# Kernel optimization log

Hardware: AMD Instinct MI355X
Metric: run time of the kernel (lower is better)

Reference implementation:

```python
"""Hybrid YOCO-style decoder trunk: short gated convolution layers followed by
multi-head latent attention (MLA) layers that all read ONE shared compressed K/V.

Inputs:
  x          (BATCH, SEQ, D_MODEL) float32 residual stream
  positions  (BATCH, SEQ) int32 token positions (rotary phase)
  + all learned parameters (per-layer params stacked on a leading layer axis)
Output:
  (BATCH, SEQ, D_MODEL) final-RMSNormed residual stream after DEPTH layers.

Layer pattern (DEPTH=4): [conv+ffn, conv+ffn] -> shared MLA K/V from stream ->
[mla+ffn, mla+ffn]; every mixer is causal.
"""
import jax, jax.numpy as jnp
from jax import lax

D_MODEL = 1024
BATCH = 16
SEQ = 2048
DEPTH = 4

N_CONV_LAYERS = DEPTH // 2
N_MLA_LAYERS = DEPTH - N_CONV_LAYERS
CONV_WIDTH = 3
V_HEAD_DIM = 128
N_HEADS = D_MODEL // V_HEAD_DIM
QK_NOPE_DIM = 128
QK_ROPE_DIM = 64
KV_LORA_RANK = D_MODEL // 4
Q_LORA_RANK = 3 * D_MODEL // 8
D_FF = -(-8 * D_MODEL // (3 * 256)) * 256
ROPE_THETA = 10000.0
RMS_EPS = 1e-6
Q_BLOCK = 128


def rms_norm(x, g):
    xf = x.astype(jnp.float32)
    y = xf * lax.rsqrt(jnp.mean(xf * xf, axis=-1, keepdims=True) + RMS_EPS)
    return (y * g.astype(jnp.float32)).astype(x.dtype)


def rope_tables(positions):
    inv_freq = ROPE_THETA ** (-jnp.arange(0, QK_ROPE_DIM, 2, dtype=jnp.float32) / QK_ROPE_DIM)
    ang = positions.astype(jnp.float32)[..., None] * inv_freq
    return jnp.cos(ang), jnp.sin(ang)


def apply_rope(x, cos, sin):
    cos = cos.astype(x.dtype)
    sin = sin.astype(x.dtype)
    x1, x2 = jnp.split(x, 2, axis=-1)
    return jnp.concatenate([x1 * cos - x2 * sin, x1 * sin + x2 * cos], axis=-1)


def short_conv_mixer(h, w_in, conv_w, w_out):
    s = h.shape[1]
    u = h @ w_in
    gate_b, gate_c, val = jnp.split(u, 3, axis=-1)
    z = gate_c * val
    zp = jnp.pad(z, ((0, 0), (CONV_WIDTH - 1, 0), (0, 0)))
    conv = sum(conv_w[k] * zp[:, k:k + s] for k in range(CONV_WIDTH))
    return (gate_b * conv) @ w_out


def swiglu_ffn(h, w13, w2):
    g, u = jnp.split(h @ w13, 2, axis=-1)
    return (jax.nn.silu(g) * u) @ w2


def shared_mla_kv(h, kv_norm_g, w_dkv, kv_latent_norm_g, w_ukv, cos, sin):
    b, s, _ = h.shape
    hn = rms_norm(h, kv_norm_g)
    ckv = hn @ w_dkv
    c_lat = rms_norm(ckv[..., :KV_LORA_RANK], kv_latent_norm_g)
    k_pe = apply_rope(ckv[..., KV_LORA_RANK:], cos, sin)
    kv = (c_lat @ w_ukv).reshape(b, s, N_HEADS, QK_NOPE_DIM + V_HEAD_DIM)
    k_nope, v = kv[..., :QK_NOPE_DIM], kv[..., QK_NOPE_DIM:]
    return k_nope, k_pe, v


def causal_block_attention(q_nope, q_pe, k_nope, k_pe, v):
    b, s = q_nope.shape[:2]
    nb = s // Q_BLOCK
    qn = q_nope.reshape(b, nb, Q_BLOCK, N_HEADS, QK_NOPE_DIM).transpose(1, 0, 2, 3, 4)
    qr = q_pe.reshape(b, nb, Q_BLOCK, N_HEADS, QK_ROPE_DIM).transpose(1, 0, 2, 3, 4)
    starts = jnp.arange(nb, dtype=jnp.int32) * Q_BLOCK
    k_idx = jnp.arange(s, dtype=jnp.int32)
    scale = (QK_NOPE_DIM + QK_ROPE_DIM) ** -0.5
    neg = jnp.finfo(jnp.float32).min

    def one_block(args):
        qn_b, qr_b, start = args
        sc = (jnp.einsum('bqhd,bkhd->bhqk', qn_b, k_nope)
              + jnp.einsum('bqhr,bkr->bhqk', qr_b, k_pe))
        sc = sc.astype(jnp.float32) * scale
        q_idx = start + jnp.arange(Q_BLOCK, dtype=jnp.int32)
        mask = k_idx[None, :] <= q_idx[:, None]
        p = jax.nn.softmax(jnp.where(mask, sc, neg), axis=-1).astype(v.dtype)
        return jnp.einsum('bhqk,bkhd->bqhd', p, v)

    out = lax.map(one_block, (qn, qr, starts))
    return out.transpose(1, 0, 2, 3, 4).reshape(b, s, N_HEADS, V_HEAD_DIM)


def mla_mixer(h, w_dq, q_norm_g, w_uq, w_o, k_nope, k_pe, v, cos_h, sin_h):
    b, s, _ = h.shape
    cq = rms_norm(h @ w_dq, q_norm_g)
    q = (cq @ w_uq).reshape(b, s, N_HEADS, QK_NOPE_DIM + QK_ROPE_DIM)
    q_nope = q[..., :QK_NOPE_DIM]
    q_pe = apply_rope(q[..., QK_NOPE_DIM:], cos_h, sin_h)
    attn = causal_block_attention(q_nope, q_pe, k_nope, k_pe, v)
    return attn.reshape(b, s, N_HEADS * V_HEAD_DIM) @ w_o


def setup_inputs(seed: int = 0) -> dict:
    key = jax.random.key(seed)
    ks = iter(jax.random.split(key, 32))
    f32 = jnp.float32
    res_scale = (2 * DEPTH) ** -0.5

    def w(shape, fan_in, extra=1.0):
        return jax.random.normal(next(ks), shape, f32) * (fan_in ** -0.5) * extra

    def gain(shape):
        return 1.0 + 0.02 * jax.random.normal(next(ks), shape, f32)

    na, nm = N_CONV_LAYERS, N_MLA_LAYERS
    x = jax.random.normal(next(ks), (BATCH, SEQ, D_MODEL), f32)
    positions = jnp.broadcast_to(jnp.arange(SEQ, dtype=jnp.int32), (BATCH, SEQ))
    return {
        "x": x,
        "positions": positions,
        "conv_norm_g": gain((na, D_MODEL)),
        "conv_w_in": w((na, D_MODEL, 3 * D_MODEL), D_MODEL),
        "conv_w": w((na, CONV_WIDTH, D_MODEL), CONV_WIDTH),
        "conv_w_out": w((na, D_MODEL, D_MODEL), D_MODEL, res_scale),
        "conv_ffn_norm_g": gain((na, D_MODEL)),
        "conv_ffn_w13": w((na, D_MODEL, 2 * D_FF), D_MODEL),
        "conv_ffn_w2": w((na, D_FF, D_MODEL), D_FF, res_scale),
        "kv_norm_g": gain((D_MODEL,)),
        "w_dkv": w((D_MODEL, KV_LORA_RANK + QK_ROPE_DIM), D_MODEL),
        "kv_latent_norm_g": gain((KV_LORA_RANK,)),
        "w_ukv": w((KV_LORA_RANK, N_HEADS * (QK_NOPE_DIM + V_HEAD_DIM)), KV_LORA_RANK),
        "mla_norm_g": gain((nm, D_MODEL)),
        "mla_w_dq": w((nm, D_MODEL, Q_LORA_RANK), D_MODEL),
        "mla_q_norm_g": gain((nm, Q_LORA_RANK)),
        "mla_w_uq": w((nm, Q_LORA_RANK, N_HEADS * (QK_NOPE_DIM + QK_ROPE_DIM)), Q_LORA_RANK),
        "mla_w_o": w((nm, N_HEADS * V_HEAD_DIM, D_MODEL), N_HEADS * V_HEAD_DIM, res_scale),
        "mla_ffn_norm_g": gain((nm, D_MODEL)),
        "mla_ffn_w13": w((nm, D_MODEL, 2 * D_FF), D_MODEL),
        "mla_ffn_w2": w((nm, D_FF, D_MODEL), D_FF, res_scale),
        "final_norm_g": gain((D_MODEL,)),
    }


def reference(x, positions,
              conv_norm_g, conv_w_in, conv_w, conv_w_out,
              conv_ffn_norm_g, conv_ffn_w13, conv_ffn_w2,
              kv_norm_g, w_dkv, kv_latent_norm_g, w_ukv,
              mla_norm_g, mla_w_dq, mla_q_norm_g, mla_w_uq, mla_w_o,
              mla_ffn_norm_g, mla_ffn_w13, mla_ffn_w2,
              final_norm_g):
    cos, sin = rope_tables(positions)
    cos_h, sin_h = cos[:, :, None, :], sin[:, :, None, :]
    h = x
    k_nope = k_pe = v = None
    for i in range(DEPTH):
        if i < N_CONV_LAYERS:
            h = h + short_conv_mixer(rms_norm(h, conv_norm_g[i]), conv_w_in[i], conv_w[i], conv_w_out[i])
            h = h + swiglu_ffn(rms_norm(h, conv_ffn_norm_g[i]), conv_ffn_w13[i], conv_ffn_w2[i])
        else:
            if i == N_CONV_LAYERS:
                k_nope, k_pe, v = shared_mla_kv(h, kv_norm_g, w_dkv, kv_latent_norm_g, w_ukv, cos, sin)
            j = i - N_CONV_LAYERS
            h = h + mla_mixer(rms_norm(h, mla_norm_g[j]), mla_w_dq[j], mla_q_norm_g[j], mla_w_uq[j],
                              mla_w_o[j], k_nope, k_pe, v, cos_h, sin_h)
            h = h + swiglu_ffn(rms_norm(h, mla_ffn_norm_g[j]), mla_ffn_w13[j], mla_ffn_w2[j])
    return rms_norm(h, final_norm_g)
```

## Files before the change

kernel.hip:

```cpp
#include <hip/hip_runtime.h>
#include <hip/hip_cooperative_groups.h>
#include <cstdio>
#include <cstdint>
namespace cg = cooperative_groups;

constexpr int T_ = 32768, DM = 1024, SEQ = 2048, NBATCH = 16, NHEAD = 8, DFF = 2816;
constexpr float RMS_EPS = 1e-6f;
constexpr float QSCALE = 0.07216878364870322f * 1.4426950408889634f;

namespace pg8 {
#define PG8_LAS __attribute__((address_space(3)))
typedef unsigned short bf16_t;
typedef short bf16x8 __attribute__((ext_vector_type(8)));
typedef float f32x4 __attribute__((ext_vector_type(4)));
typedef unsigned u32x4 __attribute__((ext_vector_type(4)));
constexpr int BM = 256, BK = 64, HALF = 128, HTB = HALF * BK * 2  , STAGE_BYTES = 8 * HTB, NXCD = 8, WGM = 8;

__host__ __device__ __forceinline__ int lds_byte(int r, int c) { const int st = (r >> 4) * 2 + (c >> 5), rr = r & 15, cc = c & 31, ob = rr * 64 + cc * 2; return st * 1024 + (ob ^ (((ob >> 9) & 1) << 5)); }
__host__ __device__ __forceinline__ void stage_rc(int b, int& R, int& C) { const int st = b / 1024, sb = b % 1024, swz = sb ^ (((sb >> 9) & 1) << 5); R = (st >> 1) * 16 + swz / 64; C = (st & 1) * 32 + (swz % 64) / 2; }
__host__ __device__ __forceinline__ int perm32(int rho) { const int n = rho >> 4, i = rho & 15; return 8 * (i >> 2) + 4 * n + (i & 3); }

struct Unit { int pm, pn; };
struct Gemm { const bf16_t* A; const bf16_t* Bt; int M, N, K; };

// ... 83 lines not shown
                    for (int m = 0; m < 4; ++m) rc[ai * 64 + m * 16] = t[ai][m]; }
            cached_pm = u.pm; }
        if (u.pn < 8) {
            const int col = u.pn * 128 + wc * 32 + 8 * fq;
#pragma unroll
            for (int ai = 0; ai < 2; ++ai)
#pragma unroll
                for (int m = 0; m < 4; ++m) { const int row = row0 + ai * HALF + m * 16; const float r1 = rc[ai * 64 + m * 16], r2 = r1 * r1;
                    *(u32x4*)(Z + (size_t)row * 1024 + col) = pk8(acc[ai][0][m][0] * acc[ai][1][m][0] * r2, acc[ai][0][m][1] * acc[ai][1][m][1] * r2); }
        } else {
            const int q = u.pn - 8;
#pragma unroll
            for (int bj = 0; bj < 2; ++bj) { const int col = q * 256 + bj * HALF + wc * 32 + 8 * fq;
                const f32x4 w0a = *(const f32x4*)(cw + col), w0b = *(const f32x4*)(cw + col + 4), w1a = *(const f32x4*)(cw + 1024 + col), w1b = *(const f32x4*)(cw + 1024 + col + 4),
                            w2a = *(const f32x4*)(cw + 2048 + col), w2b = *(const f32x4*)(cw + 2048 + col + 4);
#pragma unroll
                for (int ai = 0; ai < 2; ++ai)
#pragma unroll
                    for (int mh = 0; mh < 2; ++mh) { u32x4 zq[2][3];
#pragma unroll
                        for (int mm = 0; mm < 2; ++mm) { const int row = row0 + ai * HALF + (2 * mh + mm) * 16; const unsigned bo = (unsigned)(row * 1024 + col) * 2u; const bool ok = (row & 255) >= 2;
                            zq[mm][0] = *(const u32x4*)((const char*)Z + bo); zq[mm][1] = *(const u32x4*)((const char*)Z + (ok ? bo - 2048u : bo)); zq[mm][2] = *(const u32x4*)((const char*)Z + (ok ? bo - 4096u : bo)); }
                        asm volatile("" ::: "memory");
#pragma unroll
                        for (int mm = 0; mm < 2; ++mm) { const int m = 2 * mh + mm, row = row0 + ai * HALF + m * 16; const float r = rc[ai * 64 + m * 16]; const unsigned bo = (unsigned)(row * 1024 + col) * 2u;
                            const f32x4 ga = acc[ai][bj][m][0] * r, gb = acc[ai][bj][m][1] * r;
                            if ((row & 255) < 2) *(u32x4*)((char*)GB + bo) = pk8(ga, gb);
                            else { f32x4 z0a, z0b, z1a, z1b, z2a, z2b; unpack8(zq[mm][0], z0a, z0b); unpack8(zq[mm][1], z1a, z1b); unpack8(zq[mm][2], z2a, z2b);
                                *(u32x4*)((char*)Y + bo) = pk8(ga * (w0a * z2a + w1a * z1a + w2a * z0a), gb * (w0b * z2b + w1b * z1b + w2b * z0b)); } } } }
        }
    }
};
template <bool F32BASE> struct EpiResid {
    static constexpr bool PERM = true, AFTER_DRAIN = false;
    const float* xbase; bf16_t* hb; float* ssq;
    __device__ __forceinline__ void operator()(AccRef acc, const Unit& u, int wr, int wc, int fr, int fq) const {
        const int row0 = u.pm * BM + wr * 64 + fr, col0 = u.pn * BM + wc * 32 + 8 * fq;
        if (F32BASE) {
#pragma unroll
            for (int ai = 0; ai < 2; ++ai)
#pragma unroll
                for (int mh = 0; mh < 2; ++mh) { f32x4 b[2][2][2];
#pragma unroll
                    for (int mm = 0; mm < 2; ++mm)
#pragma unroll
                        for (int bj = 0; bj < 2; ++bj) { const size_t off = (size_t)(row0 + ai * HALF + (2 * mh + mm) * 16) * 1024 + col0 + bj * HALF; b[mm][bj][0] = *(const f32x4*)(xbase + off); b[mm][bj][1] = *(const f32x4*)(xbase + off + 4); }
                    asm volatile("" ::: "memory");
#pragma unroll
                    for (int mm = 0; mm < 2; ++mm) { const int m = 2 * mh + mm, row = row0 + ai * HALF + m * 16; float s = 0.f;
#pragma unroll
                        for (int bj = 0; bj < 2; ++bj) { const size_t off = (size_t)row * 1024 + col0 + bj * HALF; const f32x4 o0 = b[mm][bj][0] + acc[ai][bj][m][0], o1 = b[mm][bj][1] + acc[ai][bj][m][1];
                            *(u32x4*)(hb + off) = pk8(o0, o1); s += dot4(o0) + dot4(o1); }
                        s += __shfl_xor(s, 16); s += __shfl_xor(s, 32);
                        if (fq == 0) ssq[(size_t)row * 16 + u.pn * 4 + wc] = s; } }
        } else {
#pragma unroll
            for (int ai = 0; ai < 2; ++ai) { u32x4 old[4][2];
#pragma unroll
                for (int m = 0; m < 4; ++m)
#pragma unroll
                    for (int bj = 0; bj < 2; ++bj) old[m][bj] = *(const u32x4*)(hb + (size_t)(row0 + ai * HALF + m * 16) * 1024 + col0 + bj * HALF);
                asm volatile("" ::: "memory");
#pragma unroll
                for (int m = 0; m < 4; ++m) { const int row = row0 + ai * HALF + m * 16; float s = 0.f;
#pragma unroll
                    for (int bj = 0; bj < 2; ++bj) { const size_t off = (size_t)row * 1024 + col0 + bj * HALF; f32x4 b0, b1; unpack8(old[m][bj], b0, b1);
                        const f32x4 o0 = b0 + acc[ai][bj][m][0], o1 = b1 + acc[ai][bj][m][1];
                        *(u32x4*)(hb + off) = pk8(o0, o1); s += dot4(o0) + dot4(o1); }
                    s += __shfl_xor(s, 16); s += __shfl_xor(s, 32);
                    if (fq == 0) ssq[(size_t)row * 16 + u.pn * 4 + wc] = s; } }
        }
    }
};
struct EpiSwiglu {
    static constexpr bool PERM = true, AFTER_DRAIN = false;
    const float* ssq; bf16_t* ACT; PG8_LAS float* rcache; int& cached_pm;
    __device__ __forceinline__ void operator()(AccRef acc, const Unit& u, int wr, int wc, int fr, int fq) const {
        const int row0 = u.pm * BM + wr * 64 + fr; PG8_LAS float* rc = rcache + (wr * 4 + wc) * 128 + fr;
        if (u.pm != cached_pm) { float t[2][4]; wave_rstd<16>(ssq, u.pm, wr, fq * 16 + fr, 1.0f / 1024.0f, t);
            if (fq == 0) {
#pragma unroll
                for (int ai = 0; ai < 2; ++ai)
#pragma unroll
                    for (int m = 0; m < 4; ++m) rc[ai * 64 + m * 16] = t[ai][m]; }
            cached_pm = u.pm; }
        float rs[2][4];
#pragma unroll
        for (int ai = 0; ai < 2; ++ai)
#pragma unroll
            for (int m = 0; m < 4; ++m) rs[ai][m] = rc[ai * 64 + m * 16];
#pragma unroll
        for (int ai = 0; ai < 2; ++ai)
#pragma unroll
            for (int m = 0; m < 4; ++m) { const int row = row0 + ai * HALF + m * 16; const float r = rs[ai][m], c = -1.4426950408889634f * r, ir2 = __builtin_amdgcn_rcpf(r * r); f32x4 a[2];
#pragma unroll
                for (int n = 0; n < 2; ++n) { const f32x4 x = acc[ai][0][m][n] * c, gu = acc[ai][0][m][n] * acc[ai][1][m][n];
#pragma unroll
                    for (int e = 0; e < 4; ++e) a[n][e] = gu[e] * __builtin_amdgcn_rcpf(__builtin_fmaf(__builtin_amdgcn_exp2f(x[e]), ir2, ir2)); }
                __builtin_nontemporal_store(pk8(a[0], a[1]), (u32x4*)((char*)ACT + (unsigned)((row * 2816 + u.pn * 128 + wc * 32 + 8 * fq) * 2))); }
    }
};
struct EpiDKVQ {
    static constexpr bool PERM = true, AFTER_DRAIN = false;
    const float* ssq; int pn_off; bf16_t* CLAT; float* ssql; bf16_t* KPE; const float* CS; bf16_t* CQ; float* ssqq;
    __device__ __forceinline__ void operator()(AccRef acc, const Unit& u, int wr, int wc, int fr, int fq) const {
        const int row0 = u.pm * BM + wr * 64 + fr, pn = u.pn + pn_off; float rs[2][4]; wave_rstd<16>(ssq, u.pm, wr, fq * 16 + fr, 1.0f / 1024.0f, rs);
#pragma unroll
        for (int ai = 0; ai < 2; ++ai)
#pragma unroll
            for (int m = 0; m < 4; ++m) { const int row = row0 + ai * HALF + m * 16; const float r = rs[ai][m];
                if (pn == 0) { float s = 0.f;
#pragma unroll
                    for (int bj = 0; bj < 2; ++bj) { const f32x4 a = acc[ai][bj][m][0] * r, b = acc[ai][bj][m][1] * r; s += dot4(a) + dot4(b);
                        *(u32x4*)(CLAT + (size_t)row * 256 + bj * HALF + wc * 32 + 8 * fq) = pk8(a, b); }
                    s += __shfl_xor(s, 16); s += __shfl_xor(s, 32);
                    if (fq == 0) ssql[(size_t)row * 4 + wc] = s;
                } else if (pn == 1) {
                    if (wc == 0) { f32x4 o1[2], o2[2];
#pragma unroll
                        for (int n = 0; n < 2; ++n) { const f32x4 x1 = acc[ai][0][m][n] * r, x2 = acc[ai][1][m][n] * r; const float* cs = CS + ((size_t)row * 32 + 8 * fq + 4 * n) * 2;
                            const f32x4 c01 = *(const f32x4*)cs, c23 = *(const f32x4*)(cs + 4);
                            const f32x4 co = {c01[0], c01[2], c23[0], c23[2]}, si = {c01[1], c01[3], c23[1], c23[3]};
                            o1[n] = x1 * co - x2 * si; o2[n] = x1 * si + x2 * co; }
                        *(u32x4*)(KPE + (size_t)row * 64 + 8 * fq) = pk8(o1[0], o1[1]); *(u32x4*)(KPE + (size_t)row * 64 + 32 + 8 * fq) = pk8(o2[0], o2[1]); }
                } else { const int t = pn - 2; float s = 0.f;
#pragma unroll
                    for (int bj = 0; bj < 2; ++bj) { const f32x4 a = acc[ai][bj][m][0] * r, b = acc[ai][bj][m][1] * r; s += dot4(a) + dot4(b);
                        if (t == 0 || bj == 0) *(u32x4*)(CQ + (size_t)row * 384 + t * 256 + bj * HALF + wc * 32 + 8 * fq) = pk8(a, b); }
                    s += __shfl_xor(s, 16); s += __shfl_xor(s, 32);
                    if (fq == 0) ssqq[(size_t)row * 8 + t * 4 + wc] = s; } }
    }
};
struct EpiRowScale {
    static constexpr bool PERM = true, AFTER_DRAIN = false;
    const float* ssql; bf16_t* O;
    __device__ __forceinline__ void operator()(AccRef acc, const Unit& u, int wr, int wc, int fr, int fq) const {
        const int row0 = u.pm * BM + wr * 64 + fr; float rr[2][4];
#pragma unroll
        for (int ai = 0; ai < 2; ++ai)
#pragma unroll
            for (int m = 0; m < 4; ++m) rr[ai][m] = rstd_of<4>(ssql, row0 + ai * HALF + m * 16, 1.0f / 256.0f);
        asm volatile("" ::: "memory");
#pragma unroll
        for (int ai = 0; ai < 2; ++ai)
#pragma unroll
            for (int m = 0; m < 4; ++m) { const int row = row0 + ai * HALF + m * 16; const float r = rr[ai][m];
#pragma unroll
                for (int bj = 0; bj < 2; ++bj) *(u32x4*)(O + (size_t)row * 1024 + u.pn * BM + bj * HALF + wc * 32 + 8 * fq) = pk8(acc[ai][bj][m][0] * r, acc[ai][bj][m][1] * r); }
    }
};
struct EpiVT {
    static constexpr bool PERM = true, AFTER_DRAIN = false;
    const float* ssql; bf16_t* VT;
    __device__ __forceinline__ void operator()(AccRef acc, const Unit& u, int wr, int wc, int fr, int fq) const {
        const int row0 = u.pm * BM + wr * 64 + fr;
#pragma unroll
        for (int bj = 0; bj < 2; ++bj) { const int c0 = u.pn * BM + bj * HALF + wc * 32 + 8 * fq; f32x4 r0, r1;
#pragma unroll
            for (int e = 0; e < 4; ++e) { r0[e] = rstd_of<4>(ssql, c0 + e, 1.0f / 256.0f); r1[e] = rstd_of<4>(ssql, c0 + 4 + e, 1.0f / 256.0f); }
            const int b = c0 >> 11, s = c0 & 2047;
#pragma unroll
            for (int ai = 0; ai < 2; ++ai)
#pragma unroll
                for (int m = 0; m < 4; ++m) { const int row = row0 + ai * HALF + m * 16;
                    *(u32x4*)(VT + ((size_t)b * 1024 + row) * 2048 + s) = pk8(acc[ai][bj][m][0] * r0, acc[ai][bj][m][1] * r1); } }
    }
};
struct EpiQ {
    static constexpr bool PERM = true, AFTER_DRAIN = false;
    const float* ssqq; const float* CS; bf16_t* Q; float qscale;
    __device__ __forceinline__ void operator()(AccRef acc, const Unit& u, int wr, int wc, int fr, int fq) const {
        const int row0 = u.pm * BM + wr * 64 + fr; float rs[2][4]; wave_rstd<8>(ssqq, u.pm, wr, fq * 16 + fr, 1.0f / 384.0f, rs);
#pragma unroll
        for (int ai = 0; ai < 2; ++ai)
#pragma unroll
            for (int m = 0; m < 4; ++m) { const int row = row0 + ai * HALF + m * 16; const float r = rs[ai][m] * qscale;
                if (u.pn < 4) {
#pragma unroll
                    for (int bj = 0; bj < 2; ++bj) *(u32x4*)(Q + (size_t)row * 1536 + (2 * u.pn + bj) * 192 + wc * 32 + 8 * fq) = pk8(acc[ai][bj][m][0] * r, acc[ai][bj][m][1] * r);
                } else { f32x4 o1[2], o2[2];
#pragma unroll
                    for (int n = 0; n < 2; ++n) { const f32x4 x1 = acc[ai][0][m][n] * r, x2 = acc[ai][1][m][n] * r; const float* cs = CS + ((size_t)row * 32 + 8 * fq + 4 * n) * 2;
                        const f32x4 c01 = *(const f32x4*)cs, c23 = *(const f32x4*)(cs + 4);
                        const f32x4 co = {c01[0], c01[2], c23[0], c23[2]}, si = {c01[1], c01[3], c23[1], c23[3]};
                        o1[n] = x1 * co - x2 * si; o2[n] = x1 * si + x2 * co; }
                    bf16_t* qp = Q + (size_t)row * 1536 + (4 * (u.pn - 4) + wc) * 192 + 128 + 8 * fq;
                    *(u32x4*)qp = pk8(o1[0], o1[1]); *(u32x4*)(qp + 32) = pk8(o2[0], o2[1]); } }
    }
};

template <class Epi, class Sched, bool ALIGN_EPI = false, bool SP2 = false>
__device__ __forceinline__ void gemm_phase(PG8_LAS unsigned char* lds, const Gemm g, const Sched& S, const Epi& E) {
    int tid_ = threadIdx.x; asm volatile("" : "+v"(tid_));
    const int tid = tid_, wid = __builtin_amdgcn_readfirstlane(tid >> 6), lane = tid & 63, wr = wid >> 2, wc = wid & 3, fr = lane & 15, fq = lane >> 4;
    const int K = g.K, nt = K / BK;
    unsigned voffA[2], voffB[2];
#pragma unroll
    for (int i = 0; i < 2; ++i) { int R, C; stage_rc(tid * 16 + i * 8192, R, C); const int Rb = Epi::PERM ? ((R & ~31) + perm32(R & 31)) : R;
        voffA[i] = (unsigned)(R * K + C) * 2u; voffB[i] = (unsigned)(Rb * K + C) * 2u; }
    const size_t kstep = (size_t)(BK * 2);
    const size_t hstep = (size_t)HALF * K * 2;
    const size_t tstep = 2 * hstep;
    const unsigned ldsw = (unsigned)wid * 1024u;
    const int aoff = lds_byte(wr * 64 + fr, fq * 8), boff = lds_byte(wc * 32 + fr, fq * 8);
#define PG8_SA(b, h) (((b) * 2 + (h)) * HTB)
#define PG8_SB(b, h) ((4 + (b) * 2 + (h)) * HTB)
#define PG8_STAGE(bufoff, gbase, voff) do { _Pragma("unroll") for (int _i = 0; _i < 2; ++_i) \
        __builtin_amdgcn_global_load_lds((const unsigned*)((const char*)(gbase) + (voff)[_i]), (PG8_LAS unsigned*)(lds + (bufoff) + ldsw + _i * 8192), 16, 0, 0); } while (0)
#define PG8_LDA(dst, b, h) do { _Pragma("unroll") for (int m = 0; m < 4; ++m) _Pragma("unroll") for (int k = 0; k < 2; ++k) dst[m][k] = *(const PG8_LAS bf16x8*)(lds + PG8_SA(b, h) + aoff + m * 2048 + k * 1024); } while (0)
#define PG8_LDB(dst, b, h) do { _Pragma("unroll") for (int n = 0; n < 2; ++n) _Pragma("unroll") for (int k = 0; k < 2; ++k) dst[n][k] = *(const PG8_LAS bf16x8*)(lds + PG8_SB(b, h) + boff + n * 2048 + k * 1024); } while (0)
#define PG8_MMA(ai, bj, At, Bt) do { __builtin_amdgcn_s_setprio(1); _Pragma("unroll") for (int m = 0; m < 4; ++m) _Pragma("unroll") for (int n = 0; n < 2; ++n) _Pragma("unroll") for (int k = 0; k < 2; ++k) \
        acc[ai][bj][m][n] = __builtin_amdgcn_mfma_f32_16x16x32_bf16(Bt[n][k], At[m][k], acc[ai][bj][m][n], 0, 0, 0); __builtin_amdgcn_s_setprio(0); } while (0)
#define PG8_WAIT_V(n) asm volatile("s_waitcnt vmcnt(" #n ")" ::: "memory")
#define PG8_WAIT_L(n) asm volatile("s_waitcnt lgkmcnt(" #n ")" ::: "memory")
#define PG8_BAR __builtin_amdgcn_s_barrier()
#define PG8_SCHED __builtin_amdgcn_sched_barrier(0)
    Unit cur, nxt; int ui = 0;
    if (!S.next(0, cur)) return;
    f32x4 acc[2][2][4][2];
#pragma unroll
    for (int a = 0; a < 2; ++a)
#pragma unroll
        for (int b = 0; b < 2; ++b)
#pragma unroll
            for (int m = 0; m < 4; ++m)
#pragma unroll
                for (int n = 0; n < 2; ++n) acc[a][b][m][n] = (f32x4){0.f, 0.f, 0.f, 0.f};
    bf16x8 At[4][2], B0[2][2], B1[2][2];
    const char* cA = (const char*)g.A + (size_t)cur.pm * tstep; const char* cB = (const char*)g.Bt + (size_t)cur.pn * tstep;
// ... 234 lines not shown

typedef unsigned v4u __attribute__((ext_vector_type(4)));
#define XB_TMO      128
#define XB_XCNT(j)  (256  + 64 * (j))
#define XB_XSUB(j)  (1280 + 64 * (j))
#define XB_XGEN(j)  (2304 + 64 * (j))
#define XB_TOP      3328
#define XB_TOPGEN   3392
#define XCD_BAR_WORDS 3456
#define XB_SPIN_CAP (1u << 18)

__device__ __forceinline__ unsigned xb_ld(unsigned* p)              { return __hip_atomic_load(p, __ATOMIC_RELAXED, __HIP_MEMORY_SCOPE_AGENT); }
__device__ __forceinline__ unsigned xb_add(unsigned* p, unsigned v) { return __hip_atomic_fetch_add(p, v, __ATOMIC_RELAXED, __HIP_MEMORY_SCOPE_AGENT); }
__device__ __forceinline__ unsigned xb_xcc_id() { return (unsigned)__builtin_amdgcn_s_getreg((3 << 11) | 20) & 0xFu; }
#define XB_SPIN(cond, bar) do { unsigned _sp = 0; while (cond) { __builtin_amdgcn_s_sleep(1); \
    if ((++_sp & 255u) == 0u) { if (xb_ld(&(bar)[XB_TMO])) break; if (_sp > XB_SPIN_CAP) { atomicAdd(&(bar)[XB_TMO], 1u); break; } } } } while (0)

struct XcdBarrier {
    unsigned* bar; unsigned x;
    volatile LAS unsigned* st;
};

__device__ __forceinline__ XcdBarrier xcd_barrier_post(unsigned* bar, volatile LAS unsigned* st) {
    XcdBarrier b; b.bar = bar; b.x = xb_xcc_id(); b.st = st;
    if (threadIdx.x == 0) (void)xb_add(&bar[XB_XCNT(b.x)], 1u);
    return b;
}
__device__ __forceinline__ void xcd_barrier_complete(unsigned* bar, unsigned x, unsigned& nloc, unsigned& nx) {
    const unsigned G = gridDim.x * gridDim.y * gridDim.z;
    unsigned sum, cnt, mine, sp = 0u;
    for (;;) {
        sum = 0u; cnt = 0u; mine = 0u;
#pragma unroll
        for (unsigned j = 0; j < 16; ++j) { const unsigned c = xb_ld(&bar[XB_XCNT(j)]); sum += c; cnt += (c > 0u) ? 1u : 0u; mine = (j == x) ? c : mine; }
        if (sum == G) break;
        __builtin_amdgcn_s_sleep(1);
        if ((++sp & 255u) == 0u) { if (xb_ld(&bar[XB_TMO])) break; if (sp > XB_SPIN_CAP) { atomicAdd(&bar[XB_TMO], 1u); break; } }
    }
    nloc = mine > 0u ? mine : 1u; nx = cnt > 0u ? cnt : 1u;
}

__device__ __forceinline__ void xcd_barrier(const XcdBarrier& b) {
    asm volatile("s_waitcnt vmcnt(0)" ::: "memory");
    __syncthreads();
    if (threadIdx.x == 0) {
        unsigned* bar = b.bar;
        __builtin_amdgcn_s_waitcnt(0);
        unsigned nloc = b.st[0], nx = b.st[1];
        if (nloc == 0u) { xcd_barrier_complete(bar, b.x, nloc, nx); b.st[0] = nloc; b.st[1] = nx; }
        const unsigned old = xb_add(&bar[XB_XSUB(b.x)], 1u);
        const unsigned gen = old / nloc;
        if (old + 1u == (gen + 1u) * nloc) {
            __builtin_amdgcn_fence(__ATOMIC_RELEASE, "agent");
            asm volatile("s_waitcnt vmcnt(0)" ::: "memory");
            const unsigned og = xb_add(&bar[XB_TOP], 1u);
            const unsigned tg = og / nx;
            if (og + 1u == (tg + 1u) * nx) xb_add(&bar[XB_TOPGEN], 1u);
            else XB_SPIN(xb_ld(&bar[XB_TOPGEN]) == tg, bar);
            __builtin_amdgcn_fence(__ATOMIC_ACQUIRE, "agent");
            xb_add(&bar[XB_XGEN(b.x)], 1u);
            asm volatile("s_waitcnt vmcnt(0)" ::: "memory");
        } else {
            XB_SPIN(xb_ld(&bar[XB_XGEN(b.x)]) == gen, bar);
            __builtin_amdgcn_fence(__ATOMIC_ACQUIRE, "agent");
            asm volatile("s_waitcnt vmcnt(0)" ::: "memory");
        }
    }
    __syncthreads();
}

constexpr size_t MiB = 1u << 20;
constexpr size_t WS_BAR = 2 * MiB + 512 * 1024, BAR_BYTES = 16384;
constexpr size_t WS_SSQH = 0, WS_SSQL = 2 * MiB, WS_SSQQ = 3 * MiB, WS_CS = 4 * MiB, WS_HB = 12 * MiB, WS_W = 76 * MiB;
constexpr size_t SZ_WIN = (size_t)3072 * 1024 * 2, SZ_WSQ = (size_t)1024 * 1024 * 2, SZ_W13 = (size_t)5632 * 1024 * 2, SZ_W2 = (size_t)1024 * 2816 * 2;
constexpr size_t OW_WIN = 0, OW_WOUT = SZ_WIN, OW_CW13 = SZ_WIN + SZ_WSQ, OW_CW2 = OW_CW13 + SZ_W13, SZ_CONV = OW_CW2 + SZ_W2;
constexpr size_t OW_DKVQ = 2 * SZ_CONV, OW_WK = OW_DKVQ + SZ_WSQ, SZ_WK = (size_t)1024 * 256 * 2, OW_WVT = OW_WK + SZ_WK;
constexpr size_t OW_WUQ = OW_WVT + SZ_WK, SZ_WUQ = (size_t)1536 * 384 * 2, OW_WDQ1 = OW_WUQ + 2 * SZ_WUQ, SZ_WDQ1 = (size_t)512 * 1024 * 2;
constexpr size_t OW_WO = OW_WDQ1 + SZ_WDQ1, OW_MW13 = OW_WO + 2 * SZ_WSQ, OW_MW2 = OW_MW13 + 2 * SZ_W13, SZ_WALL = OW_MW2 + 2 * SZ_W2;
static_assert(SZ_WALL <= 93 * MiB, "weights");
constexpr size_t WS_KN = 169 * MiB, WS_VT = 233 * MiB, WS_KPE = 297 * MiB, WS_ACT = 301 * MiB, WS_END = 477 * MiB;
constexpr size_t WS_Z = WS_KN, WS_GB = WS_VT, WS_Y = WS_ACT;
constexpr size_t WS_Q = WS_ACT, WS_ATT = WS_ACT + 96 * MiB, WS_CLAT = WS_ACT + 96 * MiB, WS_CQ = WS_ACT + 112 * MiB;

constexpr int LDS_BYTES = 136192;

struct Params { const float* in[22]; float* out; unsigned char* ws; };

__device__ __forceinline__ float wave_sum(float v) {
#pragma unroll
    for (int o = 1; o < 64; o <<= 1) v += __shfl_xor(v, o);
    return v;
}
template <int MAP> __device__ __forceinline__ int map_src(int n0) {
    if (MAP == 0) return n0;
    if (MAP == 1) { if (n0 < 2048) { const int pn = n0 >> 8, bj = (n0 >> 7) & 1, i = n0 & 127; return 1024 + 1024 * bj + 128 * pn + i; } return n0 - 2048; }
    if (MAP == 2) { const int pn = n0 >> 8, bj = (n0 >> 7) & 1, i = n0 & 127; return bj * 2816 + 128 * pn + i; }
    if (MAP == 3) { if (n0 < 256) return n0; const int i = n0 - 256, bj = i >> 7, ii = i & 127; return ii == 0 ? 256 + 32 * bj : -1; }
    if (MAP == 4) return n0 < 384 ? n0 : -1;
    if (MAP == 5) { const int hh = n0 >> 7, i = n0 & 127; return 256 * hh + i; }
    if (MAP == 6) { const int hh = n0 >> 7, i = n0 & 127; return 256 * hh + 128 + i; }
    if (MAP == 7) { if (n0 < 1024) { const int hh = n0 >> 7, i = n0 & 127; return 192 * hh + i; }
                    const int q = n0 - 1024, pnr = q >> 8, bj = (q >> 7) & 1, i = q & 127, hh = 4 * pnr + (i >> 5); return 192 * hh + 128 + 32 * bj; }
    return n0;
}
template <int MAP> __device__ __forceinline__ void transpose_item(const float* __restrict__ W, int K, int Ns, int Nd, const float* __restrict__ gain, bf16_t* __restrict__ WT, LAS float* scr, int item, int lane) {
    const int nblk = Nd / 32, kb = item / nblk, nb = item - kb * nblk, k0 = 64 * kb, n0 = 32 * nb;
    const int src = map_src<MAP>(n0);
    float v[32];
    if (src >= 0) { const float* wp = W + (size_t)(k0 + (lane >> 5)) * Ns + src + (lane & 31);
#pragma unroll
        for (int i = 0; i < 32; ++i) v[i] = __builtin_nontemporal_load(wp + (size_t)(2 * i) * Ns);
    } else {
#pragma unroll
        for (int i = 0; i < 32; ++i) v[i] = 0.f; }
    const int c = lane & 7;
    f32x4 g0 = {1.f, 1.f, 1.f, 1.f}, g1 = g0;
    if (gain) { g0 = *(const f32x4*)(gain + k0 + 8 * c); g1 = *(const f32x4*)(gain + k0 + 8 * c + 4); }
#pragma unroll
    for (int i = 0; i < 32; ++i) scr[(2 * i + (lane >> 5)) * 33 + (lane & 31)] = v[i];
    asm volatile("s_waitcnt lgkmcnt(0)" ::: "memory");
#pragma unroll
    for (int j = 0; j < 4; ++j) { const int n = (lane >> 3) + 8 * j; const LAS float* s = scr + (8 * c) * 33 + n;
        u32x4 o; o.x = pk_bf16(s[0 * 33] * g0[0], s[1 * 33] * g0[1]); o.y = pk_bf16(s[2 * 33] * g0[2], s[3 * 33] * g0[3]); o.z = pk_bf16(s[4 * 33] * g1[0], s[5 * 33] * g1[1]); o.w = pk_bf16(s[6 * 33] * g1[2], s[7 * 33] * g1[3]);
        *(u32x4*)(WT + (size_t)(n0 + n) * K + k0 + 8 * c) = o; }
    asm volatile("s_waitcnt lgkmcnt(0)" ::: "memory");
}

__device__ __forceinline__ void prologue(const Params& p, LAS unsigned char* lds) {
    int tid_ = threadIdx.x; asm volatile("" : "+v"(tid_));
    const int tid = tid_, lane = tid & 63, wave = __builtin_amdgcn_readfirstlane(tid >> 6);
    const int gw = blockIdx.x * 8 + wave, NGW = gridDim.x * 8;
    LAS float* scr = (LAS float*)(lds + wave * 16384);
    unsigned char* ws = p.ws; bf16_t* wb = (bf16_t*)(ws + WS_W);
    constexpr int I_WIN = 16 * 96, I_SQ = 16 * 32, I_W13 = 16 * 176, I_W2 = 44 * 32, I_DKV = 16 * 16, I_DQ = 16 * 16, I_WK = 4 * 32, I_WUQ = 6 * 48;
#define BFW(off) ((bf16_t*)((unsigned char*)wb + (off)))
    int base = 0;
#define JOB(MAP, W, K, Ns, Nd, G, DST, CNT) do { for (int it = (gw + NGW - base % NGW) % NGW; it < (CNT); it += NGW) transpose_item<MAP>((W), (K), (Ns), (Nd), (G), (DST), scr, it, lane); base += (CNT); } while (0)
    for (int l = 0; l < 2; ++l) {
        JOB(1, p.in[3] + (size_t)l * 1024 * 3072, 1024, 3072, 3072, p.in[2] + l * 1024, BFW(l * SZ_CONV + OW_WIN), I_WIN);
        JOB(0, p.in[5] + (size_t)l * 1024 * 1024, 1024, 1024, 1024, (const float*)nullptr, BFW(l * SZ_CONV + OW_WOUT), I_SQ);
        JOB(2, p.in[7] + (size_t)l * 1024 * 5632, 1024, 5632, 5632, p.in[6] + l * 1024, BFW(l * SZ_CONV + OW_CW13), I_W13);
        JOB(0, p.in[8] + (size_t)l * 2816 * 1024, 2816, 1024, 1024, (const float*)nullptr, BFW(l * SZ_CONV + OW_CW2), I_W2);
    }
    JOB(3, p.in[10], 1024, 320, 512, p.in[9], BFW(OW_DKVQ), I_DKV);
    JOB(4, p.in[14], 1024, 384, 512, p.in[13], BFW(OW_DKVQ + (size_t)512 * 1024 * 2), I_DQ);
    JOB(5, p.in[12], 256, 2048, 1024, p.in[11], BFW(OW_WK), I_WK);
    JOB(6, p.in[12], 256, 2048, 1024, p.in[11], BFW(OW_WVT), I_WK);
    JOB(4, p.in[14] + (size_t)1024 * 384, 1024, 384, 512, p.in[13] + 1024, BFW(OW_WDQ1), I_DQ);
    for (int j = 0; j < 2; ++j) {
        JOB(7, p.in[16] + (size_t)j * 384 * 1536, 384, 1536, 1536, p.in[15] + j * 384, BFW(OW_WUQ + j * SZ_WUQ), I_WUQ);
        JOB(0, p.in[17] + (size_t)j * 1024 * 1024, 1024, 1024, 1024, (const float*)nullptr, BFW(OW_WO + j * SZ_WSQ), I_SQ);
        JOB(2, p.in[19] + (size_t)j * 1024 * 5632, 1024, 5632, 5632, p.in[18] + j * 1024, BFW(OW_MW13 + j * SZ_W13), I_W13);
        JOB(0, p.in[20] + (size_t)j * 2816 * 1024, 2816, 1024, 1024, (const float*)nullptr, BFW(OW_MW2 + j * SZ_W2), I_W2);
    }
#undef JOB
#undef BFW
    { const float* x = p.in[0]; bf16_t* HB = (bf16_t*)(ws + WS_HB); float* ssq = (float*)(ws + WS_SSQH);
      for (int row0 = gw * 4; row0 < T_; row0 += NGW * 4) { f32x4 v[4][4];
#pragma unroll
          for (int r = 0; r < 4; ++r)
#pragma unroll
              for (int j = 0; j < 4; ++j) v[r][j] = __builtin_nontemporal_load((const f32x4*)(x + (size_t)(row0 + r) * 1024) + lane + 64 * j);
#pragma unroll
          for (int r = 0; r < 4; ++r) { float s = 0.f;
#pragma unroll
              for (int j = 0; j < 4; ++j) { s += pg8::dot4(v[r][j]); u32x2 w; w.x = pk_bf16(v[r][j][0], v[r][j][1]); w.y = pk_bf16(v[r][j][2], v[r][j][3]); *((u32x2*)(HB + (size_t)(row0 + r) * 1024) + lane + 64 * j) = w; }
              s = wave_sum(s); if (lane < 16) ssq[(size_t)(row0 + r) * 16 + lane] = lane == 0 ? s : 0.f; } } }
    { const int* pos = (const int*)p.in[1]; float* CS = (float*)(ws + WS_CS);
      for (int idx = blockIdx.x * 512 + tid; idx < T_ * 32; idx += gridDim.x * 512) { const int row = idx >> 5, j = idx & 31;
          double f = 1.0; for (int i = 0; i < j; ++i) f *= 0.74989420933245582730;
          const float ang = (float)pos[row] * (float)f;
          const double xr = (double)ang * 0.15915494309189533577; const float fr = (float)(xr - __builtin_rint(xr));
          CS[(size_t)idx * 2] = __builtin_amdgcn_cosf(fr); CS[(size_t)idx * 2 + 1] = __builtin_amdgcn_sinf(fr); } }
}

__device__ __forceinline__ void bf8_to_f32(const u32x4 v, float* f) {
#pragma unroll
    for (int i = 0; i < 4; ++i) { f[2 * i] = __uint_as_float(v[i] << 16); f[2 * i + 1] = __uint_as_float(v[i] & 0xffff0000u); }
}
__device__ __forceinline__ void conv_phase(const bf16_t* __restrict__ Z, const bf16_t* __restrict__ GB, const float* __restrict__ cw, bf16_t* __restrict__ Y) {
    int tid_ = threadIdx.x; asm volatile("" : "+v"(tid_));
    const int tid = tid_, c8 = (tid & 127) * 8, rg = tid >> 7;
    f32x4 w0a = *(const f32x4*)(cw + c8), w0b = *(const f32x4*)(cw + c8 + 4), w1a = *(const f32x4*)(cw + 1024 + c8), w1b = *(const f32x4*)(cw + 1024 + c8 + 4), w2a = *(const f32x4*)(cw + 2048 + c8), w2b = *(const f32x4*)(cw + 2048 + c8 + 4);
    for (int ch = blockIdx.x; ch < T_ / 64; ch += gridDim.x) { const int row0 = ch * 64 + rg * 16;
        f32x4 m2a = {0.f, 0.f, 0.f, 0.f}, m2b = m2a, m1a = m2a, m1b = m2a;
        if ((row0 & (SEQ - 1)) != 0) { float f[8]; bf8_to_f32(*(const u32x4*)(Z + (size_t)(row0 - 2) * 1024 + c8), f); m2a = (f32x4){f[0], f[1], f[2], f[3]}; m2b = (f32x4){f[4], f[5], f[6], f[7]};
            bf8_to_f32(*(const u32x4*)(Z + (size_t)(row0 - 1) * 1024 + c8), f); m1a = (f32x4){f[0], f[1], f[2], f[3]}; m1b = (f32x4){f[4], f[5], f[6], f[7]}; }
#pragma unroll 4
        for (int i = 0; i < 16; ++i) { const size_t off = (size_t)(row0 + i) * 1024 + c8; float f[8], g[8];
            bf8_to_f32(*(const u32x4*)(Z + off), f); bf8_to_f32(*(const u32x4*)(GB + off), g);
            const f32x4 za = {f[0], f[1], f[2], f[3]}, zb = {f[4], f[5], f[6], f[7]}, ga = {g[0], g[1], g[2], g[3]}, gb = {g[4], g[5], g[6], g[7]};
            const f32x4 ya = ga * (w0a * m2a + w1a * m1a + w2a * za), yb = gb * (w0b * m2b + w1b * m1b + w2b * zb);
            *(u32x4*)(Y + off) = pk8(ya, yb); m2a = m1a; m2b = m1b; m1a = za; m1b = zb; }
    }
}
__device__ __forceinline__ void final_norm(float* out, const bf16_t* hb, const float* ssq, const float* g) {
    int tid_ = threadIdx.x; asm volatile("" : "+v"(tid_));
    const int tid = tid_, lane = tid & 63, wave = tid >> 6; const int gw = blockIdx.x * 8 + wave, NGW = gridDim.x * 8;
    f32x4 gv[2][2];
#pragma unroll
    for (int j = 0; j < 2; ++j) { const int c = (lane + 64 * j) * 8; gv[j][0] = *(const f32x4*)(g + c); gv[j][1] = *(const f32x4*)(g + c + 4); }
    for (int row0 = gw * 2; row0 < T_; row0 += NGW * 2) {
        float r[2]; u32x4 v[2][2];
#pragma unroll
        for (int k = 0; k < 2; ++k) { r[k] = pg8::rstd_of<16>(ssq, row0 + k, 1.0f / 1024.0f);
#pragma unroll
            for (int j = 0; j < 2; ++j) v[k][j] = *(const u32x4*)(hb + (size_t)(row0 + k) * 1024 + (lane + 64 * j) * 8); }
        asm volatile("" ::: "memory");
#pragma unroll
        for (int k = 0; k < 2; ++k)
#pragma unroll
            for (int j = 0; j < 2; ++j) { const int c = (lane + 64 * j) * 8; float f[8]; bf8_to_f32(v[k][j], f);
                *(f32x4*)(out + (size_t)(row0 + k) * 1024 + c) = (f32x4){f[0], f[1], f[2], f[3]} * r[k] * gv[j][0]; *(f32x4*)(out + (size_t)(row0 + k) * 1024 + c + 4) = (f32x4){f[4], f[5], f[6], f[7]} * r[k] * gv[j][1]; } }
}

__device__ __forceinline__ void conv_fix_rows(const bf16_t* __restrict__ Z, const bf16_t* __restrict__ GB, const float* __restrict__ cw, bf16_t* __restrict__ Y, int M, int N) {
    int tid_ = threadIdx.x; asm volatile("" : "+v"(tid_));
    const int tid = tid_;
    pg8::StaticOrder S; S.init(M, N, (int)gridDim.x, (int)blockIdx.x); pg8::Unit u;
    if (tid < 256) { const int r = tid >> 7, c8 = (tid & 127) * 8;
        const f32x4 w0a = *(const f32x4*)(cw + c8), w0b = *(const f32x4*)(cw + c8 + 4), w1a = *(const f32x4*)(cw + 1024 + c8), w1b = *(const f32x4*)(cw + 1024 + c8 + 4), w2a = *(const f32x4*)(cw + 2048 + c8), w2b = *(const f32x4*)(cw + 2048 + c8 + 4);
        for (int i = 0; S.next(i, u); ++i) { const int row = u.pm * 256 + r, t = row & (SEQ - 1); const size_t off = (size_t)row * 1024 + c8;
            f32x4 za, zb, ga, gb, z1a = {0.f, 0.f, 0.f, 0.f}, z1b = z1a, z2a = z1a, z2b = z1a;
            pg8::unpack8(*(const u32x4*)(Z + off), za, zb); pg8::unpack8(*(const u32x4*)(GB + off), ga, gb);
            if (t >= 1) pg8::unpack8(*(const u32x4*)(Z + off - 1024), z1a, z1b);
            if (t >= 2) pg8::unpack8(*(const u32x4*)(Z + off - 2048), z2a, z2b);
            *(u32x4*)(Y + off) = pk8(ga * (w0a * z2a + w1a * z1a + w2a * za), gb * (w0b * z2b + w1b * z1b + w2b * zb)); } }
    asm volatile("s_waitcnt vmcnt(0)" ::: "memory"); __syncthreads();
}

#define GEMM_PHASE(EPI, A_, B_, M_, N_, K_, E_) do { int k_ = (K_); asm volatile("" : "+s"(k_)); pg8::Gemm g_{(const bf16_t*)(A_), (const bf16_t*)(B_), (M_), (N_), k_}; pg8::StaticOrder S_; S_.init((M_), (N_), (int)gridDim.x, (int)blockIdx.x); \
        pg8::gemm_phase<EPI, pg8::StaticOrder, true, true>(lds, g_, S_, (E_)); } while (0)

typedef __attribute__((address_space(1))) unsigned char gbyte_t;
__device__ __forceinline__ unsigned char* fresh(unsigned char* q) { gbyte_t* g = (gbyte_t*)q; asm volatile("" : "+s"(g)); return (unsigned char*)g; }
#ifndef PH
#define PH 0xFFFF
#endif
#ifndef PROBE
#define PROBE 0
#endif
#define WSP(T, off) ((T*)(ws + (off)))
__global__ void __launch_bounds__(512, 2) yoco_fwd(Params p) {
    extern __shared__ __attribute__((aligned(16))) unsigned char lds_raw[];
    LAS unsigned char* lds = (LAS unsigned char*)lds_raw;
    cg::grid_group grid = cg::this_grid();
    volatile LAS unsigned* bst = (volatile LAS unsigned*)(lds + 131072);
    if (threadIdx.x < 2) bst[threadIdx.x] = 0u;
    __syncthreads();
    XcdBarrier xbar = xcd_barrier_post((unsigned*)(p.ws + WS_BAR), bst);
    if (PH & 1) prologue(p, lds);
    grid.sync();
    if (PROBE == 2) { prologue(p, lds); xcd_barrier(xbar); }
    if (PROBE == 3) { for (int i = 0; i < 20; ++i) xcd_barrier(xbar); }
    for (int l = 0; l < 2; ++l) {
        for (int rep = 0; rep < (PROBE == 5 ? 2 : 1); ++rep) {
        if (PH & 2) { unsigned char* ws = fresh(p.ws); int cpm_ = -1; pg8::EpiConvFused E{WSP(float, WS_SSQH), WSP(bf16_t, WS_Z), WSP(bf16_t, WS_GB), WSP(bf16_t, WS_Y), p.in[4] + l * 3 * 1024, (LAS float*)(lds + 132096), cpm_};
            int k_ = 1024; asm volatile("" : "+s"(k_)); pg8::Gemm g_{(const bf16_t*)(ws + WS_HB), (const bf16_t*)(ws + WS_W + l * SZ_CONV + OW_WIN), T_, 3072, k_}; pg8::TripleOrder S_; S_.init((int)gridDim.x, (int)blockIdx.x);
            pg8::gemm_phase<pg8::EpiConvFused, pg8::TripleOrder, true, true>(lds, g_, S_, E); }
        xcd_barrier(xbar);
        }
        if (PH & 8) { unsigned char* ws = fresh(p.ws); conv_fix_rows(WSP(bf16_t, WS_Z), WSP(bf16_t, WS_GB), p.in[4] + l * 3 * 1024, WSP(bf16_t, WS_Y), T_, 1024); if (l == 0) { pg8::EpiResid<true> E{p.in[0], WSP(bf16_t, WS_HB), WSP(float, WS_SSQH)}; GEMM_PHASE(pg8::EpiResid<true>, ws + WS_Y, ws + WS_W + l * SZ_CONV + OW_WOUT, T_, 1024, 1024, E); }
            else { pg8::EpiResid<false> E{nullptr, WSP(bf16_t, WS_HB), WSP(float, WS_SSQH)}; GEMM_PHASE(pg8::EpiResid<false>, ws + WS_Y, ws + WS_W + l * SZ_CONV + OW_WOUT, T_, 1024, 1024, E); } }
        xcd_barrier(xbar);
        for (int rep = 0; rep < (PROBE == 4 ? 2 : 1); ++rep) {
        if (PH & 16) { unsigned char* ws = fresh(p.ws); int cpm_ = -1; pg8::EpiSwiglu E{WSP(float, WS_SSQH), WSP(bf16_t, WS_ACT), (LAS float*)(lds + 132096), cpm_};
            GEMM_PHASE(pg8::EpiSwiglu, ws + WS_HB, ws + WS_W + l * SZ_CONV + OW_CW13, T_, 5632, 1024, E); }
        xcd_barrier(xbar);
        }
        if (PH & 8) { unsigned char* ws = fresh(p.ws); pg8::EpiResid<false> E{nullptr, WSP(bf16_t, WS_HB), WSP(float, WS_SSQH)};
            GEMM_PHASE(pg8::EpiResid<false>, ws + WS_ACT, ws + WS_W + l * SZ_CONV + OW_CW2, T_, 1024, 2816, E); }
        xcd_barrier(xbar);
    }
    for (int j = 0; j < 2; ++j) {
        if (PH & 32) { unsigned char* ws = fresh(p.ws); pg8::EpiDKVQ E{WSP(float, WS_SSQH), j == 0 ? 0 : 2, WSP(bf16_t, WS_CLAT), WSP(float, WS_SSQL), WSP(bf16_t, WS_KPE), WSP(float, WS_CS), WSP(bf16_t, WS_CQ), WSP(float, WS_SSQQ)};
            GEMM_PHASE(pg8::EpiDKVQ, ws + WS_HB, ws + WS_W + (j == 0 ? OW_DKVQ : OW_WDQ1), T_, (j == 0 ? 1024 : 512), 1024, E); }
        xcd_barrier(xbar);
        if (j == 0) {
            if (PH & 64) { unsigned char* ws = fresh(p.ws); pg8::EpiRowScale E{WSP(float, WS_SSQL), WSP(bf16_t, WS_KN)}; GEMM_PHASE(pg8::EpiRowScale, ws + WS_CLAT, ws + WS_W + OW_WK, T_, 1024, 256, E); }
            if (PH & 128) { unsigned char* ws = fresh(p.ws); pg8::EpiVT E{WSP(float, WS_SSQL), WSP(bf16_t, WS_VT)}; GEMM_PHASE(pg8::EpiVT, ws + WS_W + OW_WVT, ws + WS_CLAT, 1024, T_, 256, E); }
        }
        if (PH & 256) { unsigned char* ws = fresh(p.ws); pg8::EpiQ E{WSP(float, WS_SSQQ), WSP(float, WS_CS), WSP(bf16_t, WS_Q), QSCALE}; GEMM_PHASE(pg8::EpiQ, ws + WS_CQ, ws + WS_W + OW_WUQ + j * SZ_WUQ, T_, 1536, 384, E); }
        xcd_barrier(xbar);
        if (PROBE == 1) { unsigned char* ws = fresh(p.ws); att::attn_phase(WSP(bf16_t, WS_Q), WSP(bf16_t, WS_KN), WSP(bf16_t, WS_KPE), WSP(bf16_t, WS_VT), WSP(bf16_t, WS_ATT), lds); xcd_barrier(xbar); }
        if (PH & 512) { unsigned char* ws = fresh(p.ws); att::attn_phase(WSP(bf16_t, WS_Q), WSP(bf16_t, WS_KN), WSP(bf16_t, WS_KPE), WSP(bf16_t, WS_VT), WSP(bf16_t, WS_ATT), lds); }
        xcd_barrier(xbar);
        if (PH & 8) { unsigned char* ws = fresh(p.ws); pg8::EpiResid<false> E{nullptr, WSP(bf16_t, WS_HB), WSP(float, WS_SSQH)};
            GEMM_PHASE(pg8::EpiResid<false>, ws + WS_ATT, ws + WS_W + OW_WO + j * SZ_WSQ, T_, 1024, 1024, E); }
        xcd_barrier(xbar);
        if (PH & 16) { unsigned char* ws = fresh(p.ws); int cpm_ = -1; pg8::EpiSwiglu E{WSP(float, WS_SSQH), WSP(bf16_t, WS_ACT), (LAS float*)(lds + 132096), cpm_};
            GEMM_PHASE(pg8::EpiSwiglu, ws + WS_HB, ws + WS_W + OW_MW13 + j * SZ_W13, T_, 5632, 1024, E); }
        xcd_barrier(xbar);
        if (PH & 8) { unsigned char* ws = fresh(p.ws); pg8::EpiResid<false> E{nullptr, WSP(bf16_t, WS_HB), WSP(float, WS_SSQH)};
            GEMM_PHASE(pg8::EpiResid<false>, ws + WS_ACT, ws + WS_W + OW_MW2 + j * SZ_W2, T_, 1024, 2816, E); }
        xcd_barrier(xbar);
    }
// ... 25 lines not shown
```

Baseline: 3.644 ms.

## Precompute swiglu row factors in LDS, simplify row-scale and final-norm loops

The SwiGLU epilogue now stores the negated log2e-scaled rstd and its inverse square in an LDS cache, growing LDS by 4 KiB, so per-tile reuse avoids recomputing a reciprocal. The row-scale epilogue stops batching its rstd loads ahead of a compiler barrier and computes them inline. The final norm drops two-row batching and hoisted gamma loads for a simpler one-row-per-wave loop. The last two changes cut register pressure but lose memory-level parallelism, and the larger LDS footprint may affect occupancy.

Result: no change. 3.612 ms (-0.9%).

```diff
diff --git a/kernel.hip b/kernel.hip
--- a/kernel.hip
+++ b/kernel.hip
@@ -189,17 +189,17 @@
 #pragma unroll
                 for (int ai = 0; ai < 2; ++ai)
 #pragma unroll
-                    for (int m = 0; m < 4; ++m) rc[ai * 64 + m * 16] = t[ai][m]; }
+                    for (int m = 0; m < 4; ++m) { const float r_ = t[ai][m]; rc[ai * 64 + m * 16] = -1.4426950408889634f * r_; rc[1024 + ai * 64 + m * 16] = __builtin_amdgcn_rcpf(r_ * r_); } }
             cached_pm = u.pm; }
-        float rs[2][4];
+        float rs[2][4], rq[2][4];
 #pragma unroll
         for (int ai = 0; ai < 2; ++ai)
 #pragma unroll
-            for (int m = 0; m < 4; ++m) rs[ai][m] = rc[ai * 64 + m * 16];
+            for (int m = 0; m < 4; ++m) { rs[ai][m] = rc[ai * 64 + m * 16]; rq[ai][m] = rc[1024 + ai * 64 + m * 16]; }
 #pragma unroll
         for (int ai = 0; ai < 2; ++ai)
 #pragma unroll
-            for (int m = 0; m < 4; ++m) { const int row = row0 + ai * HALF + m * 16; const float r = rs[ai][m], c = -1.4426950408889634f * r, ir2 = __builtin_amdgcn_rcpf(r * r); f32x4 a[2];
+            for (int m = 0; m < 4; ++m) { const int row = row0 + ai * HALF + m * 16; const float c = rs[ai][m], ir2 = rq[ai][m]; f32x4 a[2];
 #pragma unroll
                 for (int n = 0; n < 2; ++n) { const f32x4 x = acc[ai][0][m][n] * c, gu = acc[ai][0][m][n] * acc[ai][1][m][n];
 #pragma unroll
@@ -242,16 +242,11 @@
     static constexpr bool PERM = true, AFTER_DRAIN = false;
     const float* ssql; bf16_t* O;
     __device__ __forceinline__ void operator()(AccRef acc, const Unit& u, int wr, int wc, int fr, int fq) const {
-        const int row0 = u.pm * BM + wr * 64 + fr; float rr[2][4];
+        const int row0 = u.pm * BM + wr * 64 + fr;
 #pragma unroll
         for (int ai = 0; ai < 2; ++ai)
 #pragma unroll
-            for (int m = 0; m < 4; ++m) rr[ai][m] = rstd_of<4>(ssql, row0 + ai * HALF + m * 16, 1.0f / 256.0f);
-        asm volatile("" ::: "memory");
-#pragma unroll
-        for (int ai = 0; ai < 2; ++ai)
-#pragma unroll
-            for (int m = 0; m < 4; ++m) { const int row = row0 + ai * HALF + m * 16; const float r = rr[ai][m];
+            for (int m = 0; m < 4; ++m) { const int row = row0 + ai * HALF + m * 16; const float r = rstd_of<4>(ssql, row, 1.0f / 256.0f);
 #pragma unroll
                 for (int bj = 0; bj < 2; ++bj) *(u32x4*)(O + (size_t)row * 1024 + u.pn * BM + bj * HALF + wc * 32 + 8 * fq) = pk8(acc[ai][bj][m][0] * r, acc[ai][bj][m][1] * r); }
     }
@@ -652,7 +647,7 @@
 constexpr size_t WS_Z = WS_KN, WS_GB = WS_VT, WS_Y = WS_ACT;
 constexpr size_t WS_Q = WS_ACT, WS_ATT = WS_ACT + 96 * MiB, WS_CLAT = WS_ACT + 96 * MiB, WS_CQ = WS_ACT + 112 * MiB;
 
-constexpr int LDS_BYTES = 136192;
+constexpr int LDS_BYTES = 140288;
 
 struct Params { const float* in[22]; float* out; unsigned char* ws; };
 
@@ -767,21 +762,11 @@
 __device__ __forceinline__ void final_norm(float* out, const bf16_t* hb, const float* ssq, const float* g) {
     int tid_ = threadIdx.x; asm volatile("" : "+v"(tid_));
     const int tid = tid_, lane = tid & 63, wave = tid >> 6; const int gw = blockIdx.x * 8 + wave, NGW = gridDim.x * 8;
-    f32x4 gv[2][2];
-#pragma unroll
-    for (int j = 0; j < 2; ++j) { const int c = (lane + 64 * j) * 8; gv[j][0] = *(const f32x4*)(g + c); gv[j][1] = *(const f32x4*)(g + c + 4); }
-    for (int row0 = gw * 2; row0 < T_; row0 += NGW * 2) {
-        float r[2]; u32x4 v[2][2];
-#pragma unroll
-        for (int k = 0; k < 2; ++k) { r[k] = pg8::rstd_of<16>(ssq, row0 + k, 1.0f / 1024.0f);
-#pragma unroll
-            for (int j = 0; j < 2; ++j) v[k][j] = *(const u32x4*)(hb + (size_t)(row0 + k) * 1024 + (lane + 64 * j) * 8); }
-        asm volatile("" ::: "memory");
-#pragma unroll
-        for (int k = 0; k < 2; ++k)
-#pragma unroll
-            for (int j = 0; j < 2; ++j) { const int c = (lane + 64 * j) * 8; float f[8]; bf8_to_f32(v[k][j], f);
-                *(f32x4*)(out + (size_t)(row0 + k) * 1024 + c) = (f32x4){f[0], f[1], f[2], f[3]} * r[k] * gv[j][0]; *(f32x4*)(out + (size_t)(row0 + k) * 1024 + c + 4) = (f32x4){f[4], f[5], f[6], f[7]} * r[k] * gv[j][1]; } }
+    for (int row = gw; row < T_; row += NGW) { const float r = pg8::rstd_of<16>(ssq, row, 1.0f / 1024.0f);
+#pragma unroll
+        for (int j = 0; j < 2; ++j) { const int c = (lane + 64 * j) * 8; const u32x4 v = *(const u32x4*)(hb + (size_t)row * 1024 + c); float f[8]; bf8_to_f32(v, f);
+            const f32x4 g0 = *(const f32x4*)(g + c), g1 = *(const f32x4*)(g + c + 4);
+            *(f32x4*)(out + (size_t)row * 1024 + c) = (f32x4){f[0], f[1], f[2], f[3]} * r * g0; *(f32x4*)(out + (size_t)row * 1024 + c + 4) = (f32x4){f[4], f[5], f[6], f[7]} * r * g1; } }
 }
 
 __device__ __forceinline__ void conv_fix_rows(const bf16_t* __restrict__ Z, const bf16_t* __restrict__ GB, const float* __restrict__ cw, bf16_t* __restrict__ Y, int M, int N) {
```
